# Performance work log

Measured on AMD Instinct MI355X. Metric: run time of the kernel, lower is better.

Reference implementation:

```python
import numpy as np
import jax, jax.numpy as jnp
from jax import lax

D_MODEL = 1024
BATCH = 2
SEQ = 8192
DEPTH = 2

HEAD_DIM = 64
ROPE_THETA = 10000.0
RMS_EPS = 1e-6
Q_BLOCK = 128
NEG_INF = -1e30
FORCE = 1e30

POOL_WINDOWS = (2, 4, 8, 16)
POOL_GROUPS = len(POOL_WINDOWS)
POOL_GROUP_DIM = D_MODEL // 16
POOL_DIM = POOL_GROUPS * POOL_GROUP_DIM
POOL_MAXW = max(POOL_WINDOWS)

NSA_HEADS = D_MODEL // 128
NSA_KV_GROUPS = 2
NSA_HPG = NSA_HEADS // NSA_KV_GROUPS
NSA_DIM = NSA_HEADS * HEAD_DIM
NSA_KV_DIM = NSA_KV_GROUPS * HEAD_DIM
CMP_BLOCK = 32
CMP_STRIDE = 16
CMP_HIDDEN = 256
SEL_BLOCK = 64
SEL_COUNT = 16
WINDOW = 512

MOBA_HEADS = 4
MOBA_DIM = MOBA_HEADS * HEAD_DIM
MOBA_BLOCK = 256
MOBA_TOPK = 3

D_FF = ((8 * D_MODEL + 3 * 256 - 1) // (3 * 256)) * 256

IN_SIZES = (POOL_DIM, NSA_DIM, 6 * NSA_KV_DIM, 3 * NSA_HEADS, 3 * MOBA_DIM, 3 * D_MODEL)
IN_COLS = sum(IN_SIZES)


def rms_norm(x, g):
    xf = x.astype(jnp.float32)
    y = xf * lax.rsqrt(jnp.mean(xf * xf, axis=-1, keepdims=True) + RMS_EPS)
    return (y * g.astype(jnp.float32)).astype(x.dtype)


def rope_tables(seq):
    pos = jnp.arange(seq, dtype=jnp.float32)
    inv_freq = ROPE_THETA ** (-jnp.arange(0, HEAD_DIM, 2, dtype=jnp.float32) / HEAD_DIM)
    ang = pos[:, None] * inv_freq[None, :]
    return jnp.cos(ang), jnp.sin(ang)


def apply_rope(x, cos, sin):
    half = HEAD_DIM // 2
    x1, x2 = x[..., :half], x[..., half:]
    c = cos[:, None, :].astype(x.dtype)
    s = sin[:, None, :].astype(x.dtype)
    return jnp.concatenate([x1 * c - x2 * s, x2 * c + x1 * s], axis=-1)


def masked_softmax(scores, mask):
    s = jnp.where(mask, scores.astype(jnp.float32), NEG_INF)
    m = jnp.max(s, axis=-1, keepdims=True)
    p = jnp.exp(s - m) * mask
    return p / jnp.maximum(jnp.sum(p, axis=-1, keepdims=True), 1e-30)


def pool_mixer(u, pool_w, pool_scale):
    B, S, C = u.shape
    uf = u.astype(jnp.float32)
    csum = jnp.concatenate([jnp.zeros((B, POOL_MAXW, C), jnp.float32), jnp.cumsum(uf, axis=1)], axis=1)
    t = jnp.arange(S)
    pooled = []
    for gi, w in enumerate(POOL_WINDOWS):
        sl = slice(gi * POOL_GROUP_DIM, (gi + 1) * POOL_GROUP_DIM)
        total = csum[:, POOL_MAXW:POOL_MAXW + S, sl] - csum[:, POOL_MAXW - w:POOL_MAXW - w + S, sl]
        count = jnp.minimum(t + 1, w).astype(jnp.float32)
        pooled.append(total / count[None, :, None])
    d = jnp.concatenate(pooled, axis=-1) - uf
    d = d.reshape(B, S, POOL_GROUPS, POOL_GROUP_DIM)
    y = jnp.einsum("bsgc,gce->bsge", d, pool_w.astype(jnp.float32)).reshape(B, S, C)
    return (y * pool_scale.astype(jnp.float32)).astype(u.dtype)


def nsa_compress(kv, pos_emb, w1, b1, w2, b2):
    B, S, G, D = kv.shape
    n_cmp = (S - CMP_BLOCK) // CMP_STRIDE + 1
    idx = jnp.arange(n_cmp)[:, None] * CMP_STRIDE + jnp.arange(CMP_BLOCK)[None, :]
    blocks = kv[:, idx] + pos_emb[:, None, :]
    flat = blocks.transpose(0, 1, 3, 2, 4).reshape(B, n_cmp, G, CMP_BLOCK * D)
    hid = jax.nn.gelu(flat @ w1 + b1)
    return hid @ w2 + b2


def nsa_mixer(q, k_cmp, v_cmp, k_sel, v_sel, k_win, v_win, gate_logits, cmp_pos, cmp_w1, cmp_b1, cmp_w2, cmp_b2):
    B, S = q.shape[0], q.shape[1]
    G, Hg, D = NSA_KV_GROUPS, NSA_HPG, HEAD_DIM
    scale = HEAD_DIM ** -0.5
    qg = q.reshape(B, S, G, Hg, D)
    kc = nsa_compress(k_cmp, cmp_pos[0], cmp_w1[0], cmp_b1[0], cmp_w2[0], cmp_b2[0])
    vc = nsa_compress(v_cmp, cmp_pos[1], cmp_w1[1], cmp_b1[1], cmp_w2[1], cmp_b2[1])
    n_cmp = kc.shape[1]
    n_sel = S // SEL_BLOCK
    n_top = min(SEL_COUNT, n_sel)
    ratio = SEL_BLOCK // CMP_STRIDE
    overlap = CMP_BLOCK // CMP_STRIDE
    agg_w = np.convolve(np.ones(ratio), np.ones(overlap))
    pad_front = overlap - 1
    pad_back = ratio * n_sel + len(agg_w) - 1 - pad_front - n_cmp
    cmp_end = jnp.arange(n_cmp) * CMP_STRIDE + CMP_BLOCK - 1
    k_sel_blk = k_sel.transpose(0, 2, 1, 3).reshape(B, G, n_sel, SEL_BLOCK, D)
    v_sel_blk = v_sel.transpose(0, 2, 1, 3).reshape(B, G, n_sel, SEL_BLOCK, D)
    k_win_pad = jnp.pad(k_win, ((0, 0), (WINDOW, 0), (0, 0), (0, 0)))
    v_win_pad = jnp.pad(v_win, ((0, 0), (WINDOW, 0), (0, 0), (0, 0)))
    b_idx = jnp.arange(B)[:, None, None, None]
    g_idx = jnp.arange(G)[None, :, None, None]
    blk = jnp.arange(n_sel)

    def chunk(c):
        q0 = c * Q_BLOCK
        tq = q0 + jnp.arange(Q_BLOCK)
        qc = lax.dynamic_slice_in_dim(qg, q0, Q_BLOCK, axis=1)
        s_cmp = jnp.einsum("bqghd,bngd->bghqn", qc, kc) * scale
        p_cmp = masked_softmax(s_cmp, cmp_end[None, :] <= tq[:, None])
        o_cmp = jnp.einsum("bghqn,bngd->bqghd", p_cmp.astype(vc.dtype), vc)
        p_grp = jnp.sum(p_cmp, axis=2)
        p_pad = jnp.pad(p_grp, ((0, 0), (0, 0), (0, 0), (pad_front, pad_back)))
        p_slc = sum(float(agg_w[w]) * p_pad[..., w:w + ratio * n_sel:ratio] for w in range(len(agg_w)))
        cur = tq // SEL_BLOCK
        started = blk[None, :] <= cur[:, None]
        forced = (blk[None, :] == 0) | (blk[None, :] == cur[:, None]) | (blk[None, :] == cur[:, None] - 1)
        s_slc = jnp.where(forced, FORCE, jnp.where(started, p_slc, NEG_INF))
        _, sel = lax.top_k(s_slc, n_top)
        kb = k_sel_blk[b_idx, g_idx, sel].reshape(B, G, Q_BLOCK, n_top * SEL_BLOCK, D)
        vb = v_sel_blk[b_idx, g_idx, sel].reshape(B, G, Q_BLOCK, n_top * SEL_BLOCK, D)
        kpos = (sel[..., None] * SEL_BLOCK + jnp.arange(SEL_BLOCK)).reshape(B, G, Q_BLOCK, n_top * SEL_BLOCK)
        m_sel = (kpos <= tq[:, None])[:, :, None]
        s_sel = jnp.einsum("bqghd,bgqnd->bghqn", qc, kb) * scale
        p_sel = masked_softmax(s_sel, m_sel)
        o_sel = jnp.einsum("bghqn,bgqnd->bqghd", p_sel.astype(vb.dtype), vb)
        kw = lax.dynamic_slice_in_dim(k_win_pad, q0, Q_BLOCK + WINDOW, axis=1)
        vw = lax.dynamic_slice_in_dim(v_win_pad, q0, Q_BLOCK + WINDOW, axis=1)
        kpos_w = q0 - WINDOW + jnp.arange(Q_BLOCK + WINDOW)
        m_win = (kpos_w[None, :] <= tq[:, None]) & (kpos_w[None, :] > tq[:, None] - WINDOW) & (kpos_w[None, :] >= 0)
        s_win = jnp.einsum("bqghd,bkgd->bghqk", qc, kw) * scale
        p_win = masked_softmax(s_win, m_win)
        o_win = jnp.einsum("bghqk,bkgd->bqghd", p_win.astype(vw.dtype), vw)
        return o_cmp, o_sel, o_win

    o_cmp, o_sel, o_win = lax.map(chunk, jnp.arange(S // Q_BLOCK))

    def unchunk(y):
        return jnp.moveaxis(y, 0, 1).reshape(B, S, NSA_HEADS, D)

    g = jax.nn.sigmoid(gate_logits)
    out = g[..., 0:1] * unchunk(o_cmp) + g[..., 1:2] * unchunk(o_sel) + g[..., 2:3] * unchunk(o_win)
    return out.reshape(B, S, NSA_DIM)


def moba_mixer(q, k, v):
    B, S, H, D = q.shape
    scale = HEAD_DIM ** -0.5
    n_blk = -(-S // MOBA_BLOCK)
    s_pad = n_blk * MOBA_BLOCK - S
    k_pad = jnp.pad(k, ((0, 0), (0, s_pad), (0, 0), (0, 0)))
    v_pad = jnp.pad(v, ((0, 0), (0, s_pad), (0, 0), (0, 0)))
    k_blk = k_pad.reshape(B, n_blk, MOBA_BLOCK, H, D).transpose(0, 3, 1, 2, 4)
    v_blk = v_pad.reshape(B, n_blk, MOBA_BLOCK, H, D).transpose(0, 3, 1, 2, 4)
    k_mean = jnp.mean(k_blk.astype(jnp.float32), axis=3).astype(k.dtype)
    n_top = max(1, min(MOBA_TOPK, n_blk - 1))
    b_idx = jnp.arange(B)[:, None, None, None]
    h_idx = jnp.arange(H)[None, :, None, None]
    blk = jnp.arange(n_blk)

    def chunk(c):
        q0 = c * Q_BLOCK
        tq = q0 + jnp.arange(Q_BLOCK)
        own = q0 // MOBA_BLOCK
        qc = lax.dynamic_slice_in_dim(q, q0, Q_BLOCK, axis=1)
        s_gate = jnp.einsum("bqhd,bhnd->bhqn", qc, k_mean).astype(jnp.float32)
        s_gate = jnp.where(blk < own, s_gate, NEG_INF)
        _, sel = lax.top_k(s_gate, n_top)
        sel_ok = sel < own
        kb = k_blk[b_idx, h_idx, sel].reshape(B, H, Q_BLOCK, n_top * MOBA_BLOCK, D)
        vb = v_blk[b_idx, h_idx, sel].reshape(B, H, Q_BLOCK, n_top * MOBA_BLOCK, D)
        s_sel = jnp.einsum("bqhd,bhqnd->bhqn", qc, kb) * scale
        m_sel = jnp.repeat(sel_ok, MOBA_BLOCK, axis=-1)
        ko = lax.dynamic_slice_in_dim(k_pad, own * MOBA_BLOCK, MOBA_BLOCK, axis=1)
        vo = lax.dynamic_slice_in_dim(v_pad, own * MOBA_BLOCK, MOBA_BLOCK, axis=1)
        s_own = jnp.einsum("bqhd,bkhd->bhqk", qc, ko) * scale
        kpos = own * MOBA_BLOCK + jnp.arange(MOBA_BLOCK)
        m_own = jnp.broadcast_to(kpos[None, :] <= tq[:, None], (B, H, Q_BLOCK, MOBA_BLOCK))
        p = masked_softmax(jnp.concatenate([s_sel, s_own], axis=-1),
                           jnp.concatenate([m_sel, m_own], axis=-1)).astype(v.dtype)
        n_s = n_top * MOBA_BLOCK
        return (jnp.einsum("bhqn,bhqnd->bqhd", p[..., :n_s], vb)
                + jnp.einsum("bhqk,bkhd->bqhd", p[..., n_s:], vo))

    out = lax.map(chunk, jnp.arange(S // Q_BLOCK))
    return jnp.moveaxis(out, 0, 1).reshape(B, S, H * D)


def setup_inputs(seed: int = 0) -> dict:
    key = jax.random.key(seed)
    ks = jax.random.split(key, 20)
    f32 = jnp.float32

    def nrm(k, shape, s):
        return jax.random.normal(k, shape, f32) * s

    return {
        "x": nrm(ks[0], (BATCH, SEQ, D_MODEL), 1.0),
        "attn_norm": 1.0 + nrm(ks[1], (DEPTH, D_MODEL), 0.05),
        "w_in": nrm(ks[2], (DEPTH, D_MODEL, IN_COLS), D_MODEL ** -0.5),
        "b_in": nrm(ks[3], (DEPTH, IN_COLS), 0.02),
        "pool_w": nrm(ks[4], (DEPTH, POOL_GROUPS, POOL_GROUP_DIM, POOL_GROUP_DIM), POOL_GROUP_DIM ** -0.5),
        "pool_scale": 1.0 + nrm(ks[5], (DEPTH, POOL_DIM), 0.05),
        "cmp_pos": nrm(ks[6], (DEPTH, 2, CMP_BLOCK, HEAD_DIM), 0.1),
        "cmp_w1": nrm(ks[7], (DEPTH, 2, CMP_BLOCK * HEAD_DIM, CMP_HIDDEN), (CMP_BLOCK * HEAD_DIM) ** -0.5),
        "cmp_b1": nrm(ks[8], (DEPTH, 2, CMP_HIDDEN), 0.02),
        "cmp_w2": nrm(ks[9], (DEPTH, 2, CMP_HIDDEN, HEAD_DIM), CMP_HIDDEN ** -0.5),
        "cmp_b2": nrm(ks[10], (DEPTH, 2, HEAD_DIM), 0.02),
        "w_br_pool": nrm(ks[11], (DEPTH, POOL_DIM, D_MODEL), POOL_DIM ** -0.5),
        "w_br_nsa": nrm(ks[12], (DEPTH, NSA_DIM, D_MODEL), NSA_DIM ** -0.5),
        "w_br_moba": nrm(ks[13], (DEPTH, MOBA_DIM, D_MODEL), MOBA_DIM ** -0.5),
        "w_out": nrm(ks[14], (DEPTH, D_MODEL, D_MODEL), D_MODEL ** -0.5),
# ... rest of the reference not shown
```

## Files before the change

### kernel.hip

```cpp
#include <hip/hip_runtime.h>
#include <hip/hip_cooperative_groups.h>
#include <cstdio>
#include <cstdint>
#include <cmath>
namespace cg = cooperative_groups;

#define LAS __attribute__((address_space(3)))
typedef unsigned short bf16_t;
typedef short bf16x8 __attribute__((ext_vector_type(8)));
typedef short s16x4 __attribute__((ext_vector_type(4)));
typedef float f32x2 __attribute__((ext_vector_type(2)));
typedef float f32x4 __attribute__((ext_vector_type(4)));
typedef float f32x16 __attribute__((ext_vector_type(16)));
typedef unsigned u32x4 __attribute__((ext_vector_type(4)));
typedef unsigned u32x2 __attribute__((ext_vector_type(2)));
typedef __bf16 bf16x2_t __attribute__((ext_vector_type(2)));

constexpr int SEQ = 8192, BATCH = 2, MTOK = BATCH * SEQ, DM = 1024, DEPTH = 2;
constexpr int IN_COLS = 5400, NIN = 5632, DFF = 2816, NGU = 5632;
constexpr float RMS_EPS = 1e-6f;
constexpr float QSCALE = 0.125f * 1.4426950408889634f;

__device__ __forceinline__ unsigned cvtpk(float lo, float hi) { f32x2 v = {lo, hi}; bf16x2_t b = __builtin_convertvector(v, bf16x2_t); return __builtin_bit_cast(unsigned, b); }
__device__ __forceinline__ float bflo(unsigned w) { return __uint_as_float(w << 16); }
// ... 189 lines not shown
                }
            }
    }
    __device__ __forceinline__ void operator()(const f32x4 (&acc)[2][2][4][2], const Unit& u, int wr, int wc, int fr, int fq) const {
        asm volatile("" : "+v"(fr), "+v"(fq));
#pragma unroll
        for (int ai = 0; ai < 2; ++ai)
#pragma unroll
            for (int m = 0; m < 4; ++m) {
                const int row = u.pm * 256 + ai * 128 + wr * 64 + m * 16 + fr;
#pragma unroll
                for (int bj = 0; bj < 2; ++bj) {
                    const int col = u.pn * 256 + bj * 128 + wc * 32 + 8 * fq;
                    const u32x4 gz = *(const u32x4*)(G + (size_t)row * 3072 + 2048 + col);
                    f32x4 v0 = acc[ai][bj][m][0], v1 = acc[ai][bj][m][1];
                    v0[0] *= fmaxf(bflo(gz[0]), 1e-20f); v0[1] *= fmaxf(bfhi(gz[0]), 1e-20f); v0[2] *= fmaxf(bflo(gz[1]), 1e-20f); v0[3] *= fmaxf(bfhi(gz[1]), 1e-20f);
                    v1[0] *= fmaxf(bflo(gz[2]), 1e-20f); v1[1] *= fmaxf(bfhi(gz[2]), 1e-20f); v1[2] *= fmaxf(bflo(gz[3]), 1e-20f); v1[3] *= fmaxf(bfhi(gz[3]), 1e-20f);
                    *(u32x4*)(out + (size_t)row * DM + col) = pack8(v0, v1);
                }
                asm volatile("" ::: "memory");
            }
    }
};
struct EpiResid {
    static constexpr bool KHOOK = false;
    const float* base; float* out; bf16_t* xb; float* ssp;
    __device__ __forceinline__ void operator()(const f32x4 (&acc)[2][2][4][2], const Unit& u, int wr, int wc, int fr, int fq) const {
        asm volatile("" : "+v"(fr), "+v"(fq));
#pragma unroll
        for (int ai = 0; ai < 2; ++ai)
#pragma unroll
            for (int m = 0; m < 4; ++m) {
                const int row = u.pm * 256 + ai * 128 + wr * 64 + m * 16 + fr;
                float ss = 0.f;
#pragma unroll
                for (int bj = 0; bj < 2; ++bj) {
                    const size_t off = (size_t)row * DM + u.pn * 256 + bj * 128 + wc * 32 + 8 * fq;
                    const f32x4 v0 = acc[ai][bj][m][0] + *(const f32x4*)(base + off), v1 = acc[ai][bj][m][1] + *(const f32x4*)(base + off + 4);
                    *(f32x4*)(out + off) = v0; *(f32x4*)(out + off + 4) = v1;
                    *(u32x4*)(xb + off) = pack8(v0, v1);
                    ss += (v0[0] * v0[0] + v0[1] * v0[1]) + (v0[2] * v0[2] + v0[3] * v0[3]) + (v1[0] * v1[0] + v1[1] * v1[1]) + (v1[2] * v1[2] + v1[3] * v1[3]);
                }
                ss += __shfl_xor(ss, 16); ss += __shfl_xor(ss, 32);
                if (fq == 0) ssp[(size_t)row * 16 + u.pn * 4 + wc] = ss;
                asm volatile("" ::: "memory");
            }
    }
};
struct EpiSwiGLU {
    static constexpr bool KHOOK = false;
    const float* ssp; bf16_t* H;
    __device__ __forceinline__ void operator()(const f32x4 (&acc)[2][2][4][2], const Unit& u, int wr, int wc, int fr, int fq) const {
        asm volatile("" : "+v"(fr), "+v"(fq));
#pragma unroll
        for (int ai = 0; ai < 2; ++ai)
#pragma unroll
            for (int m = 0; m < 4; ++m) {
                const int row = u.pm * 256 + ai * 128 + wr * 64 + m * 16 + fr;
                const float rstd = row_rstd(ssp, row);
                f32x4 o[2];
#pragma unroll
                for (int n = 0; n < 2; ++n)
#pragma unroll
                    for (int e = 0; e < 4; ++e) { const float gt = acc[ai][0][m][n][e] * rstd, up = acc[ai][1][m][n][e] * rstd; o[n][e] = gt * sigmoidf_(gt) * up; }
                *(u32x4*)(H + (size_t)row * DFF + u.pn * 128 + wc * 32 + 8 * fq) = pack8(o[0], o[1]);
                asm volatile("" ::: "memory");
            }
    }
};
#ifndef ABL_NSA_SCALE
#define ABL_NSA_SCALE
#endif
#ifndef ABL_MOBA_SCALE
#define ABL_MOBA_SCALE
#endif
namespace att {
constexpr int KCS = 1040, KSLOT = 8 * KCS, VSLOT = 8192;
constexpr int L_K0 = 0, L_K1 = KSLOT, L_V0 = 2 * KSLOT, L_V1 = 2 * KSLOT + VSLOT, L_WSF = 2 * KSLOT + 2 * VSLOT, L_PS = L_WSF + 8 * 256, L_MSK = L_PS + 64 * 128 * 4,
              L_UNI = L_MSK + 1024, L_LIST = L_UNI + 64, L_END = L_LIST + 512, L_OT = L_END + 64, L_TOTAL = L_OT + 8 * 8192;
#define LBAR() asm volatile("s_waitcnt lgkmcnt(0)\n\ts_barrier" ::: "memory")
#define LWAIT() asm volatile("s_waitcnt lgkmcnt(0)" ::: "memory")
__device__ __forceinline__ int crow(int r, int hi) { return (r & 3) + 8 * (r >> 2) + 4 * hi; }
__device__ __forceinline__ float swap_other(float v, int hi) { auto rr = __builtin_amdgcn_permlane32_swap(__float_as_uint(v), __float_as_uint(v), false, false); return __uint_as_float(hi ? rr[0] : rr[1]); }
__device__ __forceinline__ void qkt(f32x16& p0, f32x16& p1, const LAS char* Ks, const bf16x8* qr, int r32, int hi) {
    const LAS char* kb = Ks + hi * KCS + r32 * 16;
    p0 = f32x16{}; p1 = f32x16{};
#pragma unroll
    for (int d0 = 0; d0 < 4; ++d0) {
        const bf16x8 b0 = *(const LAS bf16x8*)(kb + d0 * 2 * KCS), b1 = *(const LAS bf16x8*)(kb + d0 * 2 * KCS + 512);
        p0 = __builtin_amdgcn_mfma_f32_32x32x16_bf16(b0, qr[d0], p0, 0, 0, 0); p1 = __builtin_amdgcn_mfma_f32_32x32x16_bf16(b1, qr[d0], p1, 0, 0, 0); }
}
struct VFrag { s16x4 lo[8], hi[8]; };
typedef short v4i16_t __attribute__((ext_vector_type(4)));
__device__ __forceinline__ s16x4 vtr(const LAS char* p) { return __builtin_bit_cast(s16x4, __builtin_amdgcn_ds_read_tr16_b64_v4i16((LAS v4i16_t*)p)); }
__device__ __forceinline__ void v_issue(VFrag& F, const LAS char* vp) {
#pragma unroll
    for (int d0 = 0; d0 < 2; ++d0)
#pragma unroll
        for (int ks = 0; ks < 4; ++ks) { F.lo[d0 * 4 + ks] = vtr(vp + d0 * 4096 + ks * 1024); F.hi[d0 * 4 + ks] = vtr(vp + d0 * 4096 + ks * 1024 + 512); }
}
__device__ __forceinline__ void pv(f32x16* o, VFrag& F, bf16x8 pa0, bf16x8 pa1, bf16x8 pa2, bf16x8 pa3) {
#define PK(k) (bf16x8){F.lo[k][0], F.lo[k][1], F.lo[k][2], F.lo[k][3], F.hi[k][0], F.hi[k][1], F.hi[k][2], F.hi[k][3]}
    __builtin_amdgcn_s_setprio(1);
    o[0] = __builtin_amdgcn_mfma_f32_32x32x16_bf16(pa0, PK(0), o[0], 0, 0, 0);
    o[1] = __builtin_amdgcn_mfma_f32_32x32x16_bf16(pa0, PK(4), o[1], 0, 0, 0);
    o[0] = __builtin_amdgcn_mfma_f32_32x32x16_bf16(pa1, PK(1), o[0], 0, 0, 0);
    o[1] = __builtin_amdgcn_mfma_f32_32x32x16_bf16(pa1, PK(5), o[1], 0, 0, 0);
    o[0] = __builtin_amdgcn_mfma_f32_32x32x16_bf16(pa2, PK(2), o[0], 0, 0, 0);
    o[1] = __builtin_amdgcn_mfma_f32_32x32x16_bf16(pa2, PK(6), o[1], 0, 0, 0);
    o[0] = __builtin_amdgcn_mfma_f32_32x32x16_bf16(pa3, PK(3), o[0], 0, 0, 0);
    o[1] = __builtin_amdgcn_mfma_f32_32x32x16_bf16(pa3, PK(7), o[1], 0, 0, 0);
    __builtin_amdgcn_s_setprio(0);
#undef PK
}
__device__ __forceinline__ float rowmax(const f32x16& p0, const f32x16& p1, int hi) {
    float a = __builtin_fmaxf(p0[0], p1[0]);
#pragma unroll
    for (int r = 1; r < 16; ++r) a = __builtin_fmaxf(__builtin_fmaxf(a, p0[r]), p1[r]);
    return __builtin_fmaxf(a, swap_other(a, hi));
}
struct KVRegs { u32x4 k, v; };
__device__ __forceinline__ void tile_load(KVRegs& R, const bf16_t* K, const bf16_t* V, int tid) { R.k = *(const u32x4*)(K + tid * 8); R.v = *(const u32x4*)(V + tid * 8); }
__device__ __forceinline__ void tile_store(const KVRegs& R, LAS char* Ks, LAS char* Vs, int tid) {
    const int row = tid >> 3, c = tid & 7;
    *(LAS u32x4*)(Ks + c * KCS + row * 16) = R.k;
    *(LAS u32x4*)(Vs + (c >> 2) * 4096 + (row >> 4) * 1024 + (row & 15) * 64 + (c & 3) * 16) = R.v;
}
__device__ __forceinline__ void ps_accum(const f32x16 p, int jb, LAS float* ps_row, bool writer) {
#pragma unroll
    for (int rg = 0; rg < 4; ++rg) {
        float a = 2.f * (p[4 * rg] + p[4 * rg + 1] + p[4 * rg + 2]) + p[4 * rg + 3], bq = p[4 * rg + 3];
        a += __shfl_xor(a, 1); a += __shfl_xor(a, 2); bq += __shfl_xor(bq, 1); bq += __shfl_xor(bq, 2);
        const int j = jb + 2 * rg;
        if (writer) { __hip_atomic_fetch_add(ps_row + j, a, __ATOMIC_RELAXED, __HIP_MEMORY_SCOPE_WORKGROUP); if (j + 1 < 128) __hip_atomic_fetch_add(ps_row + j + 1, bq, __ATOMIC_RELAXED, __HIP_MEMORY_SCOPE_WORKGROUP); }
    }
}
struct Ctx { LAS char* lds; LAS float* wsf; LAS float* otl; int tid, wid, lane, r32, hi, vbl; };
template <int MODE, class Src, class Msk>
__device__ __forceinline__ void run_branch(const Ctx& C, int nt, const Src& src, const Msk& msk, const bf16x8* qr, float& m, float& l, f32x16* o, float invl, LAS float* ps_row, bool ps_writer) {
    if (nt <= 0) return;
    KVRegs R; const bf16_t *kp, *vp;
    src(0, kp, vp); tile_load(R, kp, vp, C.tid);
    LBAR();
    for (int it = 0; it < nt; ++it) {
        LAS char* Ks = C.lds + ((it & 1) ? L_K1 : L_K0); LAS char* Vs = C.lds + ((it & 1) ? L_V1 : L_V0);
        tile_store(R, Ks, Vs, C.tid);
        if (it + 1 < nt) { src(it + 1, kp, vp); tile_load(R, kp, vp, C.tid); }
        int klo, khi; const bool nm = msk(it, klo, khi);
        LBAR();
        const bool kill = khi < klo;
        if (!__any(!kill)) continue;
        f32x16 p0, p1; qkt(p0, p1, Ks, qr, C.r32, C.hi);
        VFrag VF; if constexpr (MODE != 0) v_issue(VF, Vs + C.vbl);
        if (__any(nm && !kill)) {
#pragma unroll
            for (int r = 0; r < 16; ++r) { const int kv = crow(r, C.hi); if (kv < klo || kv > khi) p0[r] = -INFINITY; if (kv + 32 < klo || kv + 32 > khi) p1[r] = -INFINITY; }
        }
        if constexpr (MODE == 2) {
            const float sub = kill ? INFINITY : m;
#pragma unroll
            for (int r = 0; r < 16; ++r) { p0[r] = __builtin_amdgcn_exp2f(p0[r] - sub) * invl; p1[r] = __builtin_amdgcn_exp2f(p1[r] - sub) * invl; }
            ps_accum(p0, 16 * it + C.hi, ps_row, ps_writer); ps_accum(p1, 16 * it + 8 + C.hi, ps_row, ps_writer);
        } else {
            float rm = rowmax(p0, p1, C.hi); if (kill) rm = -INFINITY;
            const bool grow = rm > m + 8.0f;
            if (__any(grow)) {
                const float mn = grow ? rm : m, alpha = __builtin_amdgcn_exp2f(m - mn);
                l *= alpha; m = mn;
                if constexpr (MODE == 1) {
                    if (C.hi == 0) C.wsf[C.r32] = alpha;
                    LWAIT();
#pragma unroll
                    for (int r = 0; r < 16; ++r) { const float f = C.wsf[crow(r, C.hi)]; o[0][r] *= f; o[1][r] *= f; }
                    LWAIT();
                }
            }
            const float sub = kill ? INFINITY : m;
            float s = 0.f;
#pragma unroll
            for (int r = 0; r < 16; ++r) { p0[r] = __builtin_amdgcn_exp2f(p0[r] - sub); p1[r] = __builtin_amdgcn_exp2f(p1[r] - sub); s += p0[r] + p1[r]; }
            l += s;
        }
        if constexpr (MODE != 0) {
            u32x4 w0 = {cvtpk(p0[0], p0[1]), cvtpk(p0[2], p0[3]), cvtpk(p0[4], p0[5]), cvtpk(p0[6], p0[7])}, w1 = {cvtpk(p0[8], p0[9]), cvtpk(p0[10], p0[11]), cvtpk(p0[12], p0[13]), cvtpk(p0[14], p0[15])};
            u32x4 w2 = {cvtpk(p1[0], p1[1]), cvtpk(p1[2], p1[3]), cvtpk(p1[4], p1[5]), cvtpk(p1[6], p1[7])}, w3 = {cvtpk(p1[8], p1[9]), cvtpk(p1[10], p1[11]), cvtpk(p1[12], p1[13]), cvtpk(p1[14], p1[15])};
            pv(o, VF, __builtin_bit_cast(bf16x8, w0), __builtin_bit_cast(bf16x8, w1), __builtin_bit_cast(bf16x8, w2), __builtin_bit_cast(bf16x8, w3));
        }
    }
}
template <bool FIRST> __device__ __forceinline__ void merge_branch(const Ctx& C, const f32x16* o, float factor) {
    if (C.hi == 0) C.wsf[C.r32] = factor;
    LWAIT();
#pragma unroll
    for (int r = 0; r < 16; ++r) { const float f = C.wsf[crow(r, C.hi)];
        if (FIRST) { C.otl[r * 64] = o[0][r] * f; C.otl[(16 + r) * 64] = o[1][r] * f; }
        else { C.otl[r * 64] += o[0][r] * f; C.otl[(16 + r) * 64] += o[1][r] * f; } }
    LWAIT();
}
struct Bufs { const bf16_t *Qn, *KV, *Mo, *KC, *KM, *Gn; bf16_t* Abr; };
constexpr size_t KV_STRIDE = (size_t)MTOK * 128, MO_STRIDE = (size_t)MTOK * 256;

__device__ __forceinline__ void nsa_item(const Ctx& C, const Bufs& B, int b, int g, int i) {
    const int r32 = C.r32, hi = C.hi, wid = C.wid;
    const int qi = 8 * wid + (r32 >> 2), hh = r32 & 3, head = g * 4 + hh, t = 64 * i + qi, cur = i;
    const size_t bg = (size_t)(b * 2 + g) * SEQ;
    bf16x8 qr[4];
    { const bf16_t* qp = B.Qn + ((size_t)(b * 8 + head) * SEQ + t) * 64 + hi * 8;
#pragma unroll
      for (int d0 = 0; d0 < 4; ++d0) qr[d0] = *(const bf16x8*)(qp + d0 * 16); }
    const unsigned gw = *(const unsigned*)(B.Gn + ((size_t)b * SEQ + t) * 32 + head * 3 - (head & 1));
    const unsigned gw2 = *(const unsigned*)(B.Gn + ((size_t)b * SEQ + t) * 32 + head * 3 - (head & 1) + 2);
    float g0, g1, g2; if (head & 1) { g0 = bfhi(gw); g1 = bflo(gw2); g2 = bfhi(gw2); } else { g0 = bflo(gw); g1 = bfhi(gw); g2 = bflo(gw2); }
    f32x16 o[2];
    LAS float* Ps = (LAS float*)(C.lds + L_PS); LAS unsigned* Mk = (LAS unsigned*)(C.lds + L_MSK); LAS unsigned* Uni = (LAS unsigned*)(C.lds + L_UNI); LAS int* List = (LAS int*)(C.lds + L_LIST);
    const int nv = t >= 31 ? ((t - 31) >> 4) + 1 : 0;
    const int nvt = (4 * i + 3 < 511) ? 4 * i + 3 : 511, ntc = (nvt + 63) >> 6;
    const bf16_t* kc = B.KC + (size_t)(0 * 4 + b * 2 + g) * 512 * 64; const bf16_t* vc = B.KC + (size_t)(1 * 4 + b * 2 + g) * 512 * 64;
    auto srcC = [&](int it, const bf16_t*& kp, const bf16_t*& vp) { kp = kc + (size_t)it * 4096; vp = vc + (size_t)it * 4096; };
    auto mskC = [&](int it, int& klo, int& khi) { klo = 0; khi = nv - 1 - 64 * it; return khi < 63; };
    float m = -1e30f, l = 0.f;
    run_branch<0>(C, ntc, srcC, mskC, qr, m, l, o, 0.f, nullptr, false);
    l += swap_other(l, hi);
    const float invl = l > 0.f ? 1.0f / l : 0.f;
    for (int e = C.tid; e < 64 * 128; e += 512) Ps[e] = 0.f;
    if (C.tid < 8) Uni[C.tid] = 0u;
    o[0] = f32x16{}; o[1] = f32x16{};
    run_branch<2>(C, ntc, srcC, mskC, qr, m, l, o, invl, Ps + qi * 128, hh == 0);
    merge_branch<true>(C, o, g0);
    LBAR();
    {
        const int nf = cur == 0 ? 1 : (cur == 1 ? 2 : 3), kp_ = 16 - nf, lane = C.lane;
#pragma unroll 1
        for (int qq = 0; qq < 8; ++qq) {
            int q = 8 * wid + qq; asm volatile("" : "+s"(q)); LAS float* ps = Ps + q * 128;
            const int j0 = lane, j1 = lane + 64;
            const bool f0 = (j0 == 0 || j0 == cur || j0 == cur - 1) && j0 <= cur, f1 = (j1 == cur || j1 == cur - 1) && j1 <= cur;
            const bool va0 = j0 <= cur && !f0, va1 = j1 <= cur && !f1;
            const float v0 = va0 ? ps[j0] : -1.f, v1 = va1 ? ps[j1] : -1.f;
            int r0 = 0, r1 = 0;
            for (int e = 1; e <= cur; ++e) {
                float ve = ps[e]; if (e == cur || e == cur - 1) ve = -2.f;
                r0 += (ve > v0 || (ve == v0 && e < j0)) ? 1 : 0; r1 += (ve > v1 || (ve == v1 && e < j1)) ? 1 : 0;
            }
            const bool s0 = f0 || (va0 && r0 < kp_), s1 = f1 || (va1 && r1 < kp_);
            const unsigned long long b0 = __ballot(s0), b1 = __ballot(s1);
            if (lane == 0) { Mk[q * 4 + 0] = (unsigned)b0; Mk[q * 4 + 1] = (unsigned)(b0 >> 32); Mk[q * 4 + 2] = (unsigned)b1; Mk[q * 4 + 3] = (unsigned)(b1 >> 32);
                __hip_atomic_fetch_or(&Uni[0], (unsigned)b0, __ATOMIC_RELAXED, __HIP_MEMORY_SCOPE_WORKGROUP); __hip_atomic_fetch_or(&Uni[1], (unsigned)(b0 >> 32), __ATOMIC_RELAXED, __HIP_MEMORY_SCOPE_WORKGROUP); __hip_atomic_fetch_or(&Uni[2], (unsigned)b1, __ATOMIC_RELAXED, __HIP_MEMORY_SCOPE_WORKGROUP); __hip_atomic_fetch_or(&Uni[3], (unsigned)(b1 >> 32), __ATOMIC_RELAXED, __HIP_MEMORY_SCOPE_WORKGROUP); }
        }
    }
    LBAR();
    if (C.tid == 0) { int n = 0; for (int w = 0; w < 4; ++w) { unsigned u = Uni[w]; while (u) { const int bpos = __builtin_ctz(u); u &= u - 1; List[n++] = w * 32 + bpos; } } Uni[4] = (unsigned)n; }
    LBAR();
    {
        const int nsel = (int)Uni[4];
        const bf16_t* ks = B.KV + 2 * KV_STRIDE + bg * 64; const bf16_t* vs = B.KV + 3 * KV_STRIDE + bg * 64;
        auto srcS = [&](int it, const bf16_t*& kp, const bf16_t*& vp) { const int j = List[it]; kp = ks + (size_t)j * 4096; vp = vs + (size_t)j * 4096; };
        auto mskS = [&](int it, int& klo, int& khi) { const int j = List[it]; const unsigned w = Mk[qi * 4 + (j >> 5)]; const bool bit = (w >> (j & 31)) & 1u;
            klo = 0; khi = bit ? (j == cur ? qi : 63) : -1; return j == cur; };
        m = -1e30f; l = 0.f; o[0] = f32x16{}; o[1] = f32x16{};
        run_branch<1>(C, nsel, srcS, mskS, qr, m, l, o, 0.f, nullptr, false);
        l += swap_other(l, hi);
        merge_branch<false>(C, o, l > 0.f ? g1 / l : 0.f);
    }
    {
        const int tw0 = i >= 8 ? i - 8 : 0, ntw = i - tw0 + 1;
        const bf16_t* kw = B.KV + 4 * KV_STRIDE + bg * 64; const bf16_t* vw = B.KV + 5 * KV_STRIDE + bg * 64;
        auto srcW = [&](int it, const bf16_t*& kp, const bf16_t*& vp) { kp = kw + (size_t)(tw0 + it) * 4096; vp = vw + (size_t)(tw0 + it) * 4096; };
        auto mskW = [&](int it, int& klo, int& khi) { const int tw = tw0 + it; klo = (t - 511) - 64 * tw; khi = (tw == i) ? qi : 63; return tw == i || klo > 0; };
        m = -1e30f; l = 0.f; o[0] = f32x16{}; o[1] = f32x16{};
        run_branch<1>(C, ntw, srcW, mskW, qr, m, l, o, 0.f, nullptr, false);
        l += swap_other(l, hi);
        merge_branch<false>(C, o, l > 0.f ? g2 / l : 0.f);
    }
#pragma unroll
    for (int r = 0; r < 16; ++r) { const int qrow = crow(r, hi); bf16_t* dst = B.Abr + ((size_t)b * SEQ + 64 * i + 8 * wid + (qrow >> 2)) * DM + 256 + (g * 4 + (qrow & 3)) * 64 + r32;
        dst[0] = (bf16_t)(cvtpk(ABL_NSA_SCALE C.otl[r * 64], 0.f) & 0xffffu); dst[32] = (bf16_t)(cvtpk(ABL_NSA_SCALE C.otl[(16 + r) * 64], 0.f) & 0xffffu); }
}
__device__ __forceinline__ void moba_item(const Ctx& C, const Bufs& B, int b, int h, int qb) {
    const int r32 = C.r32, hi = C.hi, wid = C.wid, own = qb, t = 256 * qb + 32 * wid + r32;
    const size_t bh = (size_t)(b * 4 + h) * SEQ;
    bf16x8 qr[4];
    { const bf16_t* qp = B.Mo + (bh + t) * 64 + hi * 8;
#pragma unroll
      for (int d0 = 0; d0 < 4; ++d0) qr[d0] = *(const bf16x8*)(qp + d0 * 16); }
    LAS unsigned* Uni = (LAS unsigned*)(C.lds + L_UNI); LAS int* List = (LAS int*)(C.lds + L_LIST);
    LBAR();
    if (C.tid < 256) { const u32x4 kmv = *(const u32x4*)(B.KM + (size_t)(b * 4 + h) * 2048 + C.tid * 8); *(LAS u32x4*)(C.lds + L_K0 + (C.tid & 7) * KCS + (C.tid >> 3) * 16) = kmv; }
    if (C.tid == 0) Uni[0] = 0u;
    LBAR();
    unsigned sel = 0u;
    {
        f32x16 gs = f32x16{};
        const LAS char* kb = C.lds + L_K0 + hi * KCS + r32 * 16;
#pragma unroll
        for (int d0 = 0; d0 < 4; ++d0) gs = __builtin_amdgcn_mfma_f32_32x32x16_bf16(*(const LAS bf16x8*)(kb + d0 * 2 * KCS), qr[d0], gs, 0, 0, 0);
        float lo[16], hv[16];
#pragma unroll
        for (int r = 0; r < 16; ++r) { const float ownv = gs[r], oth = swap_other(ownv, hi); lo[r] = hi ? oth : ownv; hv[r] = hi ? ownv : oth; }
        unsigned taken = ~((1u << own) - 1u);
#pragma unroll
        for (int round = 0; round < 3; ++round) {
            float best = -INFINITY; int bi = 32;
#pragma unroll
            for (int n = 0; n < 32; ++n) { const int rr = (n & 3) + 4 * (n >> 3); const float v = ((n >> 2) & 1) ? hv[rr] : lo[rr]; if (!((taken >> n) & 1u) && v > best) { best = v; bi = n; } }
            if (bi < 32) { sel |= 1u << bi; taken |= 1u << bi; }
        }
    }
    { unsigned u = sel;
#pragma unroll
      for (int o_ = 1; o_ < 64; o_ <<= 1) u |= (unsigned)__shfl_xor((int)u, o_);
      if (C.lane == 0) __hip_atomic_fetch_or(&Uni[0], u, __ATOMIC_RELAXED, __HIP_MEMORY_SCOPE_WORKGROUP); }
    LBAR();
    if (C.tid == 0) { int n = 0; unsigned u = Uni[0]; while (u) { const int bpos = __builtin_ctz(u); u &= u - 1; List[n++] = bpos; } Uni[4] = (unsigned)n; }
    LBAR();
    const int nl = (int)Uni[4], nt = 4 * nl + 4;
    const bf16_t* kk = B.Mo + MO_STRIDE + bh * 64; const bf16_t* vv = B.Mo + 2 * MO_STRIDE + bh * 64;
    auto src = [&](int it, const bf16_t*& kp, const bf16_t*& vp) { const int T = (it < 4 * nl) ? 4 * List[it >> 2] + (it & 3) : 4 * own + (it - 4 * nl); kp = kk + (size_t)T * 4096; vp = vv + (size_t)T * 4096; };
    auto msk = [&](int it, int& klo, int& khi) { klo = 0; if (it < 4 * nl) { const bool bit = (sel >> List[it >> 2]) & 1u; khi = bit ? 63 : -1; return false; } khi = 32 * wid + r32 - 64 * (it - 4 * nl); return true; };
    float m = -1e30f, l = 0.f; f32x16 o[2] = {f32x16{}, f32x16{}};
    run_branch<1>(C, nt, src, msk, qr, m, l, o, 0.f, nullptr, false);
    l += swap_other(l, hi);
    merge_branch<true>(C, o, l > 0.f ? 1.0f / l : 0.f);
#pragma unroll
    for (int r = 0; r < 16; ++r) { const int qrow = crow(r, hi); bf16_t* dst = B.Abr + ((size_t)b * SEQ + 256 * qb + 32 * wid + qrow) * DM + 768 + h * 64 + r32;
        dst[0] = (bf16_t)(cvtpk(ABL_MOBA_SCALE C.otl[r * 64], 0.f) & 0xffffu); dst[32] = (bf16_t)(cvtpk(ABL_MOBA_SCALE C.otl[(16 + r) * 64], 0.f) & 0xffffu); }
}
}
#define XB_TMO      128
#define XB_XCNT(j)  (256  + 64 * (j))
#define XB_XSUB(j)  (1280 + 64 * (j))
#define XB_XGEN(j)  (2304 + 64 * (j))
#define XB_TOP      3328
#define XB_TOPGEN   3392
#define XCD_BAR_WORDS 3456
#define XB_SPIN_CAP (1u << 18)

__device__ __forceinline__ unsigned xb_ld(unsigned* p)              { return __hip_atomic_load(p, __ATOMIC_RELAXED, __HIP_MEMORY_SCOPE_AGENT); }
__device__ __forceinline__ unsigned xb_add(unsigned* p, unsigned v) { return __hip_atomic_fetch_add(p, v, __ATOMIC_RELAXED, __HIP_MEMORY_SCOPE_AGENT); }
__device__ __forceinline__ unsigned xb_xcc_id() { return (unsigned)__builtin_amdgcn_s_getreg((3 << 11) | 20) & 0xFu; }
#define XB_SPIN(cond, bar) do { unsigned _sp = 0; while (cond) { __builtin_amdgcn_s_sleep(1); \
    if ((++_sp & 255u) == 0u) { if (xb_ld(&(bar)[XB_TMO])) break; if (_sp > XB_SPIN_CAP) { atomicAdd(&(bar)[XB_TMO], 1u); break; } } } } while (0)

struct XcdBarrier {
    unsigned* bar; unsigned x;
    volatile LAS unsigned* st;
};

__device__ __forceinline__ XcdBarrier xcd_barrier_post(unsigned* bar, volatile LAS unsigned* st) {
    XcdBarrier b; b.bar = bar; b.x = xb_xcc_id(); b.st = st;
    if (threadIdx.x == 0) (void)xb_add(&bar[XB_XCNT(b.x)], 1u);
    return b;
}
__device__ __forceinline__ void xcd_barrier_complete(unsigned* bar, unsigned x, unsigned& nloc, unsigned& nx) {
    const unsigned G = gridDim.x * gridDim.y * gridDim.z;
    unsigned sum, cnt, mine, sp = 0u;
    for (;;) {
        sum = 0u; cnt = 0u; mine = 0u;
#pragma unroll
        for (unsigned j = 0; j < 16; ++j) { const unsigned c = xb_ld(&bar[XB_XCNT(j)]); sum += c; cnt += (c > 0u) ? 1u : 0u; mine = (j == x) ? c : mine; }
        if (sum == G) break;
        __builtin_amdgcn_s_sleep(1);
        if ((++sp & 255u) == 0u) { if (xb_ld(&bar[XB_TMO])) break; if (sp > XB_SPIN_CAP) { atomicAdd(&bar[XB_TMO], 1u); break; } }
    }
    nloc = mine > 0u ? mine : 1u; nx = cnt > 0u ? cnt : 1u;
}

__device__ __forceinline__ void xcd_barrier(const XcdBarrier& b) {
    asm volatile("s_waitcnt vmcnt(0)" ::: "memory");
    __syncthreads();
    if (threadIdx.x == 0) {
        unsigned* bar = b.bar;
        __builtin_amdgcn_s_waitcnt(0);
        unsigned nloc = b.st[0], nx = b.st[1];
        if (nloc == 0u) { xcd_barrier_complete(bar, b.x, nloc, nx); b.st[0] = nloc; b.st[1] = nx; }
        const unsigned old = xb_add(&bar[XB_XSUB(b.x)], 1u);
        const unsigned gen = old / nloc;
        if (old + 1u == (gen + 1u) * nloc) {
            __builtin_amdgcn_fence(__ATOMIC_RELEASE, "agent");
            asm volatile("s_waitcnt vmcnt(0)" ::: "memory");
            const unsigned og = xb_add(&bar[XB_TOP], 1u);
            const unsigned tg = og / nx;
            if (og + 1u == (tg + 1u) * nx) xb_add(&bar[XB_TOPGEN], 1u);
            else XB_SPIN(xb_ld(&bar[XB_TOPGEN]) == tg, bar);
            __builtin_amdgcn_fence(__ATOMIC_ACQUIRE, "agent");
            xb_add(&bar[XB_XGEN(b.x)], 1u);
            asm volatile("s_waitcnt vmcnt(0)" ::: "memory");
        } else {
            XB_SPIN(xb_ld(&bar[XB_XGEN(b.x)]) == gen, bar);
            __builtin_amdgcn_fence(__ATOMIC_ACQUIRE, "agent");
            asm volatile("s_waitcnt vmcnt(0)" ::: "memory");
        }
    }
    __syncthreads();
}

#ifndef DUP
#define DUP 0
#endif
constexpr size_t MiB = 1u << 20;
constexpr size_t WS_CTL = 0, WS_ORDER = 4096, WS_BAR = 8192;
constexpr size_t WS_W = 1 * MiB, OFF_WIN = 0, OFF_WGU = 11 * MiB, OFF_WD = 22 * MiB, OFF_WBR = 28 * MiB, OFF_WOUT = 30 * MiB, OFF_W1 = 32 * MiB, OFF_W2 = 34 * MiB,
                 OFF_BIN = 34 * MiB + 65536, OFF_CB1 = OFF_BIN + 32768  , OFF_CB2 = OFF_CB1 + 65536;
constexpr size_t WS_TAB = 36 * MiB, WS_SSP = 38 * MiB, WS_KC = 39 * MiB, WS_KM = 39 * MiB + 512 * 1024, WS_GN = 40 * MiB, WS_XB = 42 * MiB, WS_BIG = 74 * MiB,
                 WS_U = 170 * MiB, WS_QN = 178 * MiB, WS_KV = 194 * MiB, WS_MO = 218 * MiB, WS_MRG = 178 * MiB, WS_END = 242 * MiB;
constexpr int LDS_BYTES = 147456;
// ... 247 lines not shown
```

Before: 2.573 ms.

## Fold max subtraction into MFMA init, compute row sums via MFMA, radix top-k select

```diff
diff --git a/kernel.hip b/kernel.hip
--- a/kernel.hip
+++ b/kernel.hip
@@ -295,13 +295,13 @@
 #define LWAIT() asm volatile("s_waitcnt lgkmcnt(0)" ::: "memory")
 __device__ __forceinline__ int crow(int r, int hi) { return (r & 3) + 8 * (r >> 2) + 4 * hi; }
 __device__ __forceinline__ float swap_other(float v, int hi) { auto rr = __builtin_amdgcn_permlane32_swap(__float_as_uint(v), __float_as_uint(v), false, false); return __uint_as_float(hi ? rr[0] : rr[1]); }
-__device__ __forceinline__ void qkt(f32x16& p0, f32x16& p1, const LAS char* Ks, const bf16x8* qr, int r32, int hi) {
+__device__ __forceinline__ void qkt(f32x16& p0, f32x16& p1, const LAS char* Ks, const bf16x8* qr, const f32x16& cinit, int r32, int hi) {
     const LAS char* kb = Ks + hi * KCS + r32 * 16;
-    p0 = f32x16{}; p1 = f32x16{};
 #pragma unroll
     for (int d0 = 0; d0 < 4; ++d0) {
         const bf16x8 b0 = *(const LAS bf16x8*)(kb + d0 * 2 * KCS), b1 = *(const LAS bf16x8*)(kb + d0 * 2 * KCS + 512);
-        p0 = __builtin_amdgcn_mfma_f32_32x32x16_bf16(b0, qr[d0], p0, 0, 0, 0); p1 = __builtin_amdgcn_mfma_f32_32x32x16_bf16(b1, qr[d0], p1, 0, 0, 0); }
+        if (d0 == 0) { p0 = __builtin_amdgcn_mfma_f32_32x32x16_bf16(b0, qr[0], cinit, 0, 0, 0); p1 = __builtin_amdgcn_mfma_f32_32x32x16_bf16(b1, qr[0], cinit, 0, 0, 0); }
+        else { p0 = __builtin_amdgcn_mfma_f32_32x32x16_bf16(b0, qr[d0], p0, 0, 0, 0); p1 = __builtin_amdgcn_mfma_f32_32x32x16_bf16(b1, qr[d0], p1, 0, 0, 0); } }
 }
 struct VFrag { s16x4 lo[8], hi[8]; };
 typedef short v4i16_t __attribute__((ext_vector_type(4)));
@@ -312,17 +312,22 @@
 #pragma unroll
         for (int ks = 0; ks < 4; ++ks) { F.lo[d0 * 4 + ks] = vtr(vp + d0 * 4096 + ks * 1024); F.hi[d0 * 4 + ks] = vtr(vp + d0 * 4096 + ks * 1024 + 512); }
 }
-__device__ __forceinline__ void pv(f32x16* o, VFrag& F, bf16x8 pa0, bf16x8 pa1, bf16x8 pa2, bf16x8 pa3) {
+template <bool SUM> __device__ __forceinline__ void pv(f32x16* o, f32x16& osum, VFrag& F, bf16x8 pa0, bf16x8 pa1, bf16x8 pa2, bf16x8 pa3) {
 #define PK(k) (bf16x8){F.lo[k][0], F.lo[k][1], F.lo[k][2], F.lo[k][3], F.hi[k][0], F.hi[k][1], F.hi[k][2], F.hi[k][3]}
+    const bf16x8 ones = {0x3F80, 0x3F80, 0x3F80, 0x3F80, 0x3F80, 0x3F80, 0x3F80, 0x3F80};
     __builtin_amdgcn_s_setprio(1);
     o[0] = __builtin_amdgcn_mfma_f32_32x32x16_bf16(pa0, PK(0), o[0], 0, 0, 0);
     o[1] = __builtin_amdgcn_mfma_f32_32x32x16_bf16(pa0, PK(4), o[1], 0, 0, 0);
+    if (SUM) osum = __builtin_amdgcn_mfma_f32_32x32x16_bf16(pa0, ones, osum, 0, 0, 0);
     o[0] = __builtin_amdgcn_mfma_f32_32x32x16_bf16(pa1, PK(1), o[0], 0, 0, 0);
     o[1] = __builtin_amdgcn_mfma_f32_32x32x16_bf16(pa1, PK(5), o[1], 0, 0, 0);
+    if (SUM) osum = __builtin_amdgcn_mfma_f32_32x32x16_bf16(pa1, ones, osum, 0, 0, 0);
     o[0] = __builtin_amdgcn_mfma_f32_32x32x16_bf16(pa2, PK(2), o[0], 0, 0, 0);
     o[1] = __builtin_amdgcn_mfma_f32_32x32x16_bf16(pa2, PK(6), o[1], 0, 0, 0);
+    if (SUM) osum = __builtin_amdgcn_mfma_f32_32x32x16_bf16(pa2, ones, osum, 0, 0, 0);
     o[0] = __builtin_amdgcn_mfma_f32_32x32x16_bf16(pa3, PK(3), o[0], 0, 0, 0);
     o[1] = __builtin_amdgcn_mfma_f32_32x32x16_bf16(pa3, PK(7), o[1], 0, 0, 0);
+    if (SUM) osum = __builtin_amdgcn_mfma_f32_32x32x16_bf16(pa3, ones, osum, 0, 0, 0);
     __builtin_amdgcn_s_setprio(0);
 #undef PK
 }
@@ -349,57 +354,85 @@
     }
 }
 struct Ctx { LAS char* lds; LAS float* wsf; LAS float* otl; int tid, wid, lane, r32, hi, vbl; };
+struct RowSt { float m, l; bool started; f32x16 negm, osum; };
+__device__ __forceinline__ void rowst_init(RowSt& S) { S.m = 0.f; S.l = 0.f; S.started = false; S.negm = f32x16{}; S.osum = f32x16{}; asm volatile("" : "+v"(S.negm)); }
+__device__ __forceinline__ void rowst_fixed(RowSt& S, float ref) { S.m = ref; S.l = 0.f; S.started = true; S.osum = f32x16{};
+#pragma unroll
+    for (int r = 0; r < 16; ++r) S.negm[r] = -ref;
+    asm volatile("" : "+v"(S.negm)); }
 template <int MODE, class Src, class Msk>
-__device__ __forceinline__ void run_branch(const Ctx& C, int nt, const Src& src, const Msk& msk, const bf16x8* qr, float& m, float& l, f32x16* o, float invl, LAS float* ps_row, bool ps_writer) {
-    if (nt <= 0) return;
-    KVRegs R; const bf16_t *kp, *vp;
-    src(0, kp, vp); tile_load(R, kp, vp, C.tid);
+__device__ __forceinline__ void run_branch(const Ctx& C, int nt, const Src& src, const Msk& msk, const bf16x8* qr, RowSt& S, f32x16* o, LAS float* ps_row, bool ps_writer, KVRegs& R, bool pre, const bf16_t* nk, const bf16_t* nv) {
+    const bf16_t *kp, *vp;
+    if (!pre) { src(0, kp, vp); tile_load(R, kp, vp, C.tid); }
     LBAR();
     for (int it = 0; it < nt; ++it) {
         LAS char* Ks = C.lds + ((it & 1) ? L_K1 : L_K0); LAS char* Vs = C.lds + ((it & 1) ? L_V1 : L_V0);
         tile_store(R, Ks, Vs, C.tid);
-        if (it + 1 < nt) { src(it + 1, kp, vp); tile_load(R, kp, vp, C.tid); }
+        if (it + 1 < nt) { src(it + 1, kp, vp); tile_load(R, kp, vp, C.tid); } else if (nk) tile_load(R, nk, nv, C.tid);
         int klo, khi; const bool nm = msk(it, klo, khi);
         LBAR();
         const bool kill = khi < klo;
         if (!__any(!kill)) continue;
-        f32x16 p0, p1; qkt(p0, p1, Ks, qr, C.r32, C.hi);
+        f32x16 p0, p1; qkt(p0, p1, Ks, qr, S.negm, C.r32, C.hi);
         VFrag VF; if constexpr (MODE != 0) v_issue(VF, Vs + C.vbl);
         if (__any(nm && !kill)) {
 #pragma unroll
             for (int r = 0; r < 16; ++r) { const int kv = crow(r, C.hi); if (kv < klo || kv > khi) p0[r] = -INFINITY; if (kv + 32 < klo || kv + 32 > khi) p1[r] = -INFINITY; }
         }
-        if constexpr (MODE == 2) {
-            const float sub = kill ? INFINITY : m;
-#pragma unroll
-            for (int r = 0; r < 16; ++r) { p0[r] = __builtin_amdgcn_exp2f(p0[r] - sub) * invl; p1[r] = __builtin_amdgcn_exp2f(p1[r] - sub) * invl; }
-            ps_accum(p0, 16 * it + C.hi, ps_row, ps_writer); ps_accum(p1, 16 * it + 8 + C.hi, ps_row, ps_writer);
-        } else {
+        if constexpr (MODE != 2) {
             float rm = rowmax(p0, p1, C.hi); if (kill) rm = -INFINITY;
-            const bool grow = rm > m + 8.0f;
+            const bool first = !S.started && rm > -INFINITY, grow = first || rm > 8.0f;
             if (__any(grow)) {
-                const float mn = grow ? rm : m, alpha = __builtin_amdgcn_exp2f(m - mn);
-                l *= alpha; m = mn;
+                const float d = grow ? rm : 0.f, alpha = first ? 1.0f : __builtin_amdgcn_exp2f(-d);
+                S.m += d; S.started = S.started || first;
+#pragma unroll
+                for (int r = 0; r < 16; ++r) { S.negm[r] = -S.m; p0[r] -= d; p1[r] -= d; }
+                if constexpr (MODE == 0) S.l *= alpha;
                 if constexpr (MODE == 1) {
                     if (C.hi == 0) C.wsf[C.r32] = alpha;
                     LWAIT();
 #pragma unroll
-                    for (int r = 0; r < 16; ++r) { const float f = C.wsf[crow(r, C.hi)]; o[0][r] *= f; o[1][r] *= f; }
+                    for (int r = 0; r < 16; ++r) { const float f = C.wsf[crow(r, C.hi)]; o[0][r] *= f; o[1][r] *= f; S.osum[r] *= f; }
                     LWAIT();
                 }
             }
-            const float sub = kill ? INFINITY : m;
+        }
+#pragma unroll
+        for (int r = 0; r < 16; ++r) { p0[r] = __builtin_amdgcn_exp2f(p0[r]); p1[r] = __builtin_amdgcn_exp2f(p1[r]); }
+        if constexpr (MODE == 0) {
             float s = 0.f;
 #pragma unroll
-            for (int r = 0; r < 16; ++r) { p0[r] = __builtin_amdgcn_exp2f(p0[r] - sub); p1[r] = __builtin_amdgcn_exp2f(p1[r] - sub); s += p0[r] + p1[r]; }
-            l += s;
+            for (int r = 0; r < 16; ++r) s += p0[r] + p1[r];
+            S.l += kill ? 0.f : s;
+        }
+        if constexpr (MODE == 2) {
+            if (__any(kill)) {
+#pragma unroll
+                for (int r = 0; r < 16; ++r) { p0[r] = kill ? 0.f : p0[r]; p1[r] = kill ? 0.f : p1[r]; }
+            }
+            ps_accum(p0, 16 * it + C.hi, ps_row, ps_writer); ps_accum(p1, 16 * it + 8 + C.hi, ps_row, ps_writer);
         }
         if constexpr (MODE != 0) {
             u32x4 w0 = {cvtpk(p0[0], p0[1]), cvtpk(p0[2], p0[3]), cvtpk(p0[4], p0[5]), cvtpk(p0[6], p0[7])}, w1 = {cvtpk(p0[8], p0[9]), cvtpk(p0[10], p0[11]), cvtpk(p0[12], p0[13]), cvtpk(p0[14], p0[15])};
             u32x4 w2 = {cvtpk(p1[0], p1[1]), cvtpk(p1[2], p1[3]), cvtpk(p1[4], p1[5]), cvtpk(p1[6], p1[7])}, w3 = {cvtpk(p1[8], p1[9]), cvtpk(p1[10], p1[11]), cvtpk(p1[12], p1[13]), cvtpk(p1[14], p1[15])};
-            pv(o, VF, __builtin_bit_cast(bf16x8, w0), __builtin_bit_cast(bf16x8, w1), __builtin_bit_cast(bf16x8, w2), __builtin_bit_cast(bf16x8, w3));
-        }
-    }
+            if constexpr (MODE == 1) {
+                if (__any(kill)) {
+#pragma unroll
+                    for (int e = 0; e < 4; ++e) { w0[e] = kill ? 0u : w0[e]; w1[e] = kill ? 0u : w1[e]; w2[e] = kill ? 0u : w2[e]; w3[e] = kill ? 0u : w3[e]; }
+                }
+            }
+            pv<MODE == 1>(o, S.osum, VF, __builtin_bit_cast(bf16x8, w0), __builtin_bit_cast(bf16x8, w1), __builtin_bit_cast(bf16x8, w2), __builtin_bit_cast(bf16x8, w3));
+        }
+    }
+}
+template <bool FIRST> __device__ __forceinline__ void merge_branch_n(const Ctx& C, const f32x16* o, const f32x16& osum, float gate) {
+    if (C.hi == 0) C.wsf[C.r32] = gate;
+    LWAIT();
+#pragma unroll
+    for (int r = 0; r < 16; ++r) { const float den = osum[r], f = den > 0.f ? C.wsf[crow(r, C.hi)] * __builtin_amdgcn_rcpf(den) : 0.f;
+        if (FIRST) { C.otl[r * 64] = o[0][r] * f; C.otl[(16 + r) * 64] = o[1][r] * f; }
+        else { C.otl[r * 64] += o[0][r] * f; C.otl[(16 + r) * 64] += o[1][r] * f; } }
+    LWAIT();
 }
 template <bool FIRST> __device__ __forceinline__ void merge_branch(const Ctx& C, const f32x16* o, float factor) {
     if (C.hi == 0) C.wsf[C.r32] = factor;
@@ -431,14 +464,15 @@
     const bf16_t* kc = B.KC + (size_t)(0 * 4 + b * 2 + g) * 512 * 64; const bf16_t* vc = B.KC + (size_t)(1 * 4 + b * 2 + g) * 512 * 64;
     auto srcC = [&](int it, const bf16_t*& kp, const bf16_t*& vp) { kp = kc + (size_t)it * 4096; vp = vc + (size_t)it * 4096; };
     auto mskC = [&](int it, int& klo, int& khi) { klo = 0; khi = nv - 1 - 64 * it; return khi < 63; };
-    float m = -1e30f, l = 0.f;
-    run_branch<0>(C, ntc, srcC, mskC, qr, m, l, o, 0.f, nullptr, false);
-    l += swap_other(l, hi);
-    const float invl = l > 0.f ? 1.0f / l : 0.f;
+    RowSt S; rowst_init(S);
+    KVRegs R;
+    run_branch<0>(C, ntc, srcC, mskC, qr, S, o, nullptr, false, R, false, kc, vc);
+    const float lt = S.l + swap_other(S.l, hi);
+    rowst_fixed(S, lt > 0.f ? S.m + __builtin_amdgcn_logf(lt) : 0.f);
     for (int e = C.tid; e < 64 * 128; e += 512) Ps[e] = 0.f;
     if (C.tid < 8) Uni[C.tid] = 0u;
     o[0] = f32x16{}; o[1] = f32x16{};
-    run_branch<2>(C, ntc, srcC, mskC, qr, m, l, o, invl, Ps + qi * 128, hh == 0);
+    run_branch<2>(C, ntc, srcC, mskC, qr, S, o, Ps + qi * 128, hh == 0, R, true, B.KV + 2 * KV_STRIDE + bg * 64, B.KV + 3 * KV_STRIDE + bg * 64);
     merge_branch<true>(C, o, g0);
     LBAR();
     {
@@ -449,13 +483,13 @@
             const int j0 = lane, j1 = lane + 64;
             const bool f0 = (j0 == 0 || j0 == cur || j0 == cur - 1) && j0 <= cur, f1 = (j1 == cur || j1 == cur - 1) && j1 <= cur;
             const bool va0 = j0 <= cur && !f0, va1 = j1 <= cur && !f1;
-            const float v0 = va0 ? ps[j0] : -1.f, v1 = va1 ? ps[j1] : -1.f;
-            int r0 = 0, r1 = 0;
-            for (int e = 1; e <= cur; ++e) {
-                float ve = ps[e]; if (e == cur || e == cur - 1) ve = -2.f;
-                r0 += (ve > v0 || (ve == v0 && e < j0)) ? 1 : 0; r1 += (ve > v1 || (ve == v1 && e < j1)) ? 1 : 0;
-            }
-            const bool s0 = f0 || (va0 && r0 < kp_), s1 = f1 || (va1 && r1 < kp_);
+            const unsigned k0 = va0 ? __float_as_uint(ps[j0]) + 1u : 0u, k1 = va1 ? __float_as_uint(ps[j1]) + 1u : 0u;
+            unsigned T = 0u;
+            for (int bit = 30; bit >= 0; --bit) { const unsigned cand = T | (1u << bit); const int cnt = __popcll(__ballot(k0 >= cand)) + __popcll(__ballot(k1 >= cand)); if (cnt >= kp_) T = cand; }
+            const int need = kp_ - (__popcll(__ballot(k0 > T)) + __popcll(__ballot(k1 > T)));
+            const unsigned long long t0 = __ballot(k0 == T), t1 = __ballot(k1 == T), below = (1ull << lane) - 1ull;
+            const int pre0 = __popcll(t0 & below), pre1 = __popcll(t0) + __popcll(t1 & below);
+            const bool s0 = f0 || (k0 > 0u && (k0 > T || (k0 == T && pre0 < need))), s1 = f1 || (k1 > 0u && (k1 > T || (k1 == T && pre1 < need)));
             const unsigned long long b0 = __ballot(s0), b1 = __ballot(s1);
             if (lane == 0) { Mk[q * 4 + 0] = (unsigned)b0; Mk[q * 4 + 1] = (unsigned)(b0 >> 32); Mk[q * 4 + 2] = (unsigned)b1; Mk[q * 4 + 3] = (unsigned)(b1 >> 32);
                 __hip_atomic_fetch_or(&Uni[0], (unsigned)b0, __ATOMIC_RELAXED, __HIP_MEMORY_SCOPE_WORKGROUP); __hip_atomic_fetch_or(&Uni[1], (unsigned)(b0 >> 32), __ATOMIC_RELAXED, __HIP_MEMORY_SCOPE_WORKGROUP); __hip_atomic_fetch_or(&Uni[2], (unsigned)b1, __ATOMIC_RELAXED, __HIP_MEMORY_SCOPE_WORKGROUP); __hip_atomic_fetch_or(&Uni[3], (unsigned)(b1 >> 32), __ATOMIC_RELAXED, __HIP_MEMORY_SCOPE_WORKGROUP); }
@@ -470,20 +504,19 @@
         auto srcS = [&](int it, const bf16_t*& kp, const bf16_t*& vp) { const int j = List[it]; kp = ks + (size_t)j * 4096; vp = vs + (size_t)j * 4096; };
         auto mskS = [&](int it, int& klo, int& khi) { const int j = List[it]; const unsigned w = Mk[qi * 4 + (j >> 5)]; const bool bit = (w >> (j & 31)) & 1u;
             klo = 0; khi = bit ? (j == cur ? qi : 63) : -1; return j == cur; };
-        m = -1e30f; l = 0.f; o[0] = f32x16{}; o[1] = f32x16{};
-        run_branch<1>(C, nsel, srcS, mskS, qr, m, l, o, 0.f, nullptr, false);
-        l += swap_other(l, hi);
-        merge_branch<false>(C, o, l > 0.f ? g1 / l : 0.f);
+        rowst_init(S); o[0] = f32x16{}; o[1] = f32x16{};
+        const int tw0n = i >= 8 ? i - 8 : 0;
+        run_branch<1>(C, nsel, srcS, mskS, qr, S, o, nullptr, false, R, true, B.KV + 4 * KV_STRIDE + bg * 64 + (size_t)tw0n * 4096, B.KV + 5 * KV_STRIDE + bg * 64 + (size_t)tw0n * 4096);
+        merge_branch_n<false>(C, o, S.osum, g1);
     }
     {
         const int tw0 = i >= 8 ? i - 8 : 0, ntw = i - tw0 + 1;
         const bf16_t* kw = B.KV + 4 * KV_STRIDE + bg * 64; const bf16_t* vw = B.KV + 5 * KV_STRIDE + bg * 64;
         auto srcW = [&](int it, const bf16_t*& kp, const bf16_t*& vp) { kp = kw + (size_t)(tw0 + it) * 4096; vp = vw + (size_t)(tw0 + it) * 4096; };
         auto mskW = [&](int it, int& klo, int& khi) { const int tw = tw0 + it; klo = (t - 511) - 64 * tw; khi = (tw == i) ? qi : 63; return tw == i || klo > 0; };
-        m = -1e30f; l = 0.f; o[0] = f32x16{}; o[1] = f32x16{};
-        run_branch<1>(C, ntw, srcW, mskW, qr, m, l, o, 0.f, nullptr, false);
-        l += swap_other(l, hi);
-        merge_branch<false>(C, o, l > 0.f ? g2 / l : 0.f);
+        rowst_init(S); o[0] = f32x16{}; o[1] = f32x16{};
+        run_branch<1>(C, ntw, srcW, mskW, qr, S, o, nullptr, false, R, true, nullptr, nullptr);
+        merge_branch_n<false>(C, o, S.osum, g2);
     }
 #pragma unroll
     for (int r = 0; r < 16; ++r) { const int qrow = crow(r, hi); bf16_t* dst = B.Abr + ((size_t)b * SEQ + 64 * i + 8 * wid + (qrow >> 2)) * DM + 256 + (g * 4 + (qrow & 3)) * 64 + r32;
@@ -530,10 +563,10 @@
     const bf16_t* kk = B.Mo + MO_STRIDE + bh * 64; const bf16_t* vv = B.Mo + 2 * MO_STRIDE + bh * 64;
     auto src = [&](int it, const bf16_t*& kp, const bf16_t*& vp) { const int T = (it < 4 * nl) ? 4 * List[it >> 2] + (it & 3) : 4 * own + (it - 4 * nl); kp = kk + (size_t)T * 4096; vp = vv + (size_t)T * 4096; };
     auto msk = [&](int it, int& klo, int& khi) { klo = 0; if (it < 4 * nl) { const bool bit = (sel >> List[it >> 2]) & 1u; khi = bit ? 63 : -1; return false; } khi = 32 * wid + r32 - 64 * (it - 4 * nl); return true; };
-    float m = -1e30f, l = 0.f; f32x16 o[2] = {f32x16{}, f32x16{}};
-    run_branch<1>(C, nt, src, msk, qr, m, l, o, 0.f, nullptr, false);
-    l += swap_other(l, hi);
-    merge_branch<true>(C, o, l > 0.f ? 1.0f / l : 0.f);
+    RowSt S; rowst_init(S); f32x16 o[2] = {f32x16{}, f32x16{}};
+    KVRegs R;
+    run_branch<1>(C, nt, src, msk, qr, S, o, nullptr, false, R, false, nullptr, nullptr);
+    merge_branch_n<true>(C, o, S.osum, 1.0f);
 #pragma unroll
     for (int r = 0; r < 16; ++r) { const int qrow = crow(r, hi); bf16_t* dst = B.Abr + ((size_t)b * SEQ + 256 * qb + 32 * wid + qrow) * DM + 768 + h * 64 + r32;
         dst[0] = (bf16_t)(cvtpk(ABL_MOBA_SCALE C.otl[r * 64], 0.f) & 0xffffu); dst[32] = (bf16_t)(cvtpk(ABL_MOBA_SCALE C.otl[(16 + r) * 64], 0.f) & 0xffffu); }
```

Result: faster. 2.509 ms (-2.5%).
